# Kernel optimization log

Measured on AMD Instinct MI355X. Metric: run time of the kernel, lower is better.

## Reference

```python
"""One layer of a hybrid decoder trunk with parallel head groups (Hymba-style), followed by the final RMSNorm.

Inputs:
  x   (BATCH, SEQ, D_MODEL) float32  residual stream
  mem (BATCH, MEM_LEN, D_MODEL) float32  fixed memory tokens
  plus learned parameters (see setup_inputs).
Output: (BATCH, SEQ, D_MODEL).

Per layer:
  1. x += W_out( concat[ norm(dilated-window attention heads), norm(short gated conv channels) ] ),
     with both head groups cut from ONE combined input projection of rmsnorm(x).
  2. x += 4-head cross-attention from rmsnorm(x) into rmsnorm(mem).
  3. x += squared-ReLU MLP(rmsnorm(x)).
Then a final RMSNorm.
"""
import math
import jax, jax.numpy as jnp
from jax import lax

D_MODEL = 1024
BATCH = 8
SEQ = 4096
DEPTH = 1

MEM_LEN = 256
ATT_WIDTH = D_MODEL // 2
HEAD_DIM = 64
N_ATT_HEADS = ATT_WIDTH // HEAD_DIM
CONV_WIDTH = D_MODEL - ATT_WIDTH
CONV_K = 3
DILATED_PATTERNS = ((128, 1), (512, 4), (2048, 16))
N_MEM_HEADS = 4
MEM_HEAD_DIM = D_MODEL // N_MEM_HEADS
D_FF = 4 * D_MODEL
NORM_EPS = 1e-6
NEG_INF = -1e30
IN_COLS = 3 * ATT_WIDTH + 3 * CONV_WIDTH


def rms_norm(x, g):
    xf = x.astype(jnp.float32)
    y = xf * lax.rsqrt(jnp.mean(xf * xf, axis=-1, keepdims=True) + NORM_EPS)
    return (y * g.astype(jnp.float32)).astype(x.dtype)


def dilated_window_attention(q, k, v, window, dilation):
    """Causal dilated sliding-window attention, NoPE.
    q, k, v: (B, S, H, E). Query t attends to keys t - j*dilation, j = 0..window//dilation.
    Keys are gathered by stride: positions are regrouped by residue mod dilation, giving
    subsequences on which the pattern is a plain causal band of window//dilation steps,
    evaluated as banded blocks (current block + previous block).
    Returns output (B, S, H, E) and log softmax denominator (B, S, H) in float32."""
    b, s, h, e = q.shape
    steps = window // dilation
    span = steps * dilation
    s_pad = -(-s // span) * span
    nb = s_pad // span
    pad = ((0, 0), (0, s_pad - s), (0, 0), (0, 0))

    def blocks(t):
        return jnp.pad(t, pad).reshape(b, nb, steps, dilation, h, e)

    def with_prev(t):
        prev = jnp.pad(t, ((0, 0), (1, 0), (0, 0), (0, 0), (0, 0), (0, 0)))[:, :-1]
        return jnp.concatenate([prev, t], axis=2)

    qb = blocks(q)
    kk = with_prev(blocks(k))
    vv = with_prev(blocks(v))
    scale = 1.0 / math.sqrt(e)
    scores = jnp.einsum('bnqrhe,bnkrhe->bnrhqk', qb, kk).astype(jnp.float32) * scale
    i = jnp.arange(steps)[:, None]
    j = jnp.arange(2 * steps)[None, :]
    band = (j >= i) & (j <= i + steps)
    has_prev = (jnp.arange(nb) > 0)[:, None, None]
    valid = band[None] & (has_prev | (j[None] >= steps))
    scores = jnp.where(valid[None, :, None, None], scores, NEG_INF)
    lse = jax.nn.logsumexp(scores, axis=-1)
    p = jnp.exp(scores - lse[..., None]).astype(v.dtype)
    o = jnp.einsum('bnrhqk,bnkrhe->bnqrhe', p, vv)
    o = o.reshape(b, s_pad, h, e)[:, :s]
    lse = jnp.transpose(lse, (0, 1, 4, 2, 3)).reshape(b, s_pad, h)[:, :s]
    return o, lse


def short_gated_conv(bg, cg, xc, conv_w):
    """y = B * causal_depthwise_conv3(C * x); inputs (B, S, CONV_WIDTH), conv_w (CONV_K, CONV_WIDTH)."""
    u = cg * xc
    up = jnp.pad(u, ((0, 0), (CONV_K - 1, 0), (0, 0)))
    s = u.shape[1]
    conv = sum(up[:, tap:tap + s] * conv_w[tap] for tap in range(CONV_K))
    return bg * conv


def hybrid_mixer(h, w_in, conv_w, g_attn_out, g_conv_out, w_out):
    b, s, _ = h.shape
    proj = h @ w_in
    q, k, v, bg, cg, xc = jnp.split(proj, 6, axis=-1)
    q = q.reshape(b, s, N_ATT_HEADS, HEAD_DIM)
    k = k.reshape(b, s, N_ATT_HEADS, HEAD_DIM)
    v = v.reshape(b, s, N_ATT_HEADS, HEAD_DIM)
    outs, lses = [], []
    for window, dilation in DILATED_PATTERNS:
        o, lse = dilated_window_attention(q, k, v, window, dilation)
        outs.append(o)
        lses.append(lse)
    mix_w = jax.nn.softmax(jnp.stack(lses, axis=0), axis=0)
    attn = jnp.einsum('pbsh,pbshe->bshe', mix_w, jnp.stack(outs, axis=0).astype(jnp.float32))
    attn = attn.astype(h.dtype).reshape(b, s, ATT_WIDTH)
    conv = short_gated_conv(bg, cg, xc, conv_w)
    merged = jnp.concatenate([rms_norm(attn, g_attn_out), rms_norm(conv, g_conv_out)], axis=-1)
    return merged @ w_out


def memory_cross_attention(h, mem_n, w_q_mem, w_kv_mem, w_o_mem):
    b, s, _ = h.shape
    q = (h @ w_q_mem).reshape(b, s, N_MEM_HEADS, MEM_HEAD_DIM)
    kv = mem_n @ w_kv_mem
    k, v = jnp.split(kv, 2, axis=-1)
    k = k.reshape(b, MEM_LEN, N_MEM_HEADS, MEM_HEAD_DIM)
    v = v.reshape(b, MEM_LEN, N_MEM_HEADS, MEM_HEAD_DIM)
    scores = jnp.einsum('bshe,bmhe->bhsm', q, k).astype(jnp.float32) / math.sqrt(MEM_HEAD_DIM)
    p = jax.nn.softmax(scores, axis=-1).astype(v.dtype)
    o = jnp.einsum('bhsm,bmhe->bshe', p, v).reshape(b, s, D_MODEL)
    return o @ w_o_mem


def squared_relu_mlp(h, w_up, w_down):
    a = jax.nn.relu(h @ w_up)
    return (a * a) @ w_down


def setup_inputs(seed: int = 0) -> dict:
    key = jax.random.key(seed)
    ks = jax.random.split(key, 17)
    f32 = jnp.float32

    def dense(k, fan_in, shape, gain=1.0):
        return jax.random.normal(k, shape, f32) * (gain * fan_in ** -0.5)

    def gain(k, n):
        return 1.0 + 0.02 * jax.random.normal(k, (n,), f32)

    return {
        "x": jax.random.normal(ks[0], (BATCH, SEQ, D_MODEL), f32),
        "mem": jax.random.normal(ks[1], (BATCH, MEM_LEN, D_MODEL), f32),
        "g_mix": gain(ks[2], D_MODEL),
        "w_in": dense(ks[3], D_MODEL, (D_MODEL, IN_COLS)),
        "conv_w": dense(ks[4], CONV_K, (CONV_K, CONV_WIDTH)),
        "g_attn_out": gain(ks[5], ATT_WIDTH),
        "g_conv_out": gain(ks[6], CONV_WIDTH),
        "w_out": dense(ks[7], D_MODEL, (D_MODEL, D_MODEL), 0.5),
        "g_xattn": gain(ks[8], D_MODEL),
        "g_mem": gain(ks[9], D_MODEL),
        "w_q_mem": dense(ks[10], D_MODEL, (D_MODEL, D_MODEL)),
        "w_kv_mem": dense(ks[11], D_MODEL, (D_MODEL, 2 * D_MODEL)),
        "w_o_mem": dense(ks[12], D_MODEL, (D_MODEL, D_MODEL), 0.5),
        "g_mlp": gain(ks[13], D_MODEL),
        "w_up": dense(ks[14], D_MODEL, (D_MODEL, D_FF)),
        "w_down": dense(ks[15], D_FF, (D_FF, D_MODEL), 0.5),
        "g_final": gain(ks[16], D_MODEL),
    }


def reference(x, mem, g_mix, w_in, conv_w, g_attn_out, g_conv_out, w_out,
              g_xattn, g_mem, w_q_mem, w_kv_mem, w_o_mem,
              g_mlp, w_up, w_down, g_final):
    for _ in range(DEPTH):
        x = x + hybrid_mixer(rms_norm(x, g_mix), w_in, conv_w, g_attn_out, g_conv_out, w_out)
        x = x + memory_cross_attention(rms_norm(x, g_xattn), rms_norm(mem, g_mem),
                                       w_q_mem, w_kv_mem, w_o_mem)
        x = x + squared_relu_mlp(rms_norm(x, g_mlp), w_up, w_down)
    return rms_norm(x, g_final)
```

## Files before the change

kernel.hip:

```cpp
#include <hip/hip_runtime.h>
#include <hip/hip_cooperative_groups.h>
#include <cstdio>
#include <cstdint>
namespace cg = cooperative_groups;

#ifndef N_LAUNCHES
#define N_LAUNCHES 1
#endif
#ifndef NAIVE_ATTN
#define NAIVE_ATTN 0
#endif

namespace pg8 {
#define PG8_LAS __attribute__((address_space(3)))
typedef unsigned short bf16_t;
typedef short bf16x8 __attribute__((ext_vector_type(8)));
typedef float f32x4 __attribute__((ext_vector_type(4)));
typedef unsigned u32x4 __attribute__((ext_vector_type(4)));
constexpr int BM = 256, BK = 64, HALF = 128, HTB = HALF * BK * 2  , STAGE_BYTES = 8 * HTB, NXCD = 8, WGM = 8;

__host__ __device__ __forceinline__ int lds_byte(int r, int c) { const int st = (r >> 4) * 2 + (c >> 5), rr = r & 15, cc = c & 31, ob = rr * 64 + cc * 2; return st * 1024 + (ob ^ (((ob >> 9) & 1) << 5)); }
__host__ __device__ __forceinline__ void stage_rc(int b, int& R, int& C) { const int st = b / 1024, sb = b % 1024, swz = sb ^ (((sb >> 9) & 1) << 5); R = (st >> 1) * 16 + swz / 64; C = (st & 1) * 32 + (swz % 64) / 2; }
__host__ __device__ __forceinline__ int perm32(int rho) { const int n = rho >> 4, i = rho & 15; return 8 * (i >> 2) + 4 * n + (i & 3); }

// ... 25 lines not shown
#pragma unroll
    for (int ai = 0; ai < 2; ++ai)
#pragma unroll
        for (int m = 0; m < 4; ++m) { float s = (t[ai][m][0] + t[ai][m][1]) + (t[ai][m][2] + t[ai][m][3]); s += __shfl_xor(s, 16); s += __shfl_xor(s, 32); rs[ai][m] = 1.0f / sqrtf(s * (1.0f / 1024.0f) + 1e-6f); }
}
struct EpiStore {
    static constexpr bool PERM = true, AFTER_DRAIN = false;
    bf16_t* O; int ldc; int npn_scaled; float scale0;
    __device__ __forceinline__ void operator()(f32x4 (&acc)[2][2][4][2], const Unit& u, int wr, int wc, int fr, int fq) const {
        const int row0 = u.pm * BM + wr * 64 + fr, col0 = u.pn * BM + wc * 32 + 8 * fq;
        const float sc = (u.pn < npn_scaled) ? scale0 : 1.0f;
#pragma unroll
        for (int ai = 0; ai < 2; ++ai)
#pragma unroll
            for (int m = 0; m < 4; ++m) { bf16_t* rowp = O + (size_t)(row0 + ai * HALF + m * 16) * ldc + col0;
#pragma unroll
                for (int bj = 0; bj < 2; ++bj) *(u32x4*)(rowp + bj * HALF) = pack8(acc[ai][bj][m][0] * sc, acc[ai][bj][m][1] * sc); }
    }
};
template <bool BASE_BF16> struct EpiResid {
    static constexpr bool PERM = true, AFTER_DRAIN = false;
    const void* base; float* out; bf16_t* xb; float* SS;
    __device__ __forceinline__ void operator()(f32x4 (&acc)[2][2][4][2], const Unit& u, int wr, int wc, int fr, int fq) const {
        const int row0 = u.pm * BM + wr * 64 + fr, col0 = u.pn * BM + wc * 32 + 8 * fq;
#pragma unroll
        for (int ai = 0; ai < 2; ++ai) {
            u32x4 wb[4][2]; f32x4 fb[4][2][2];
#pragma unroll
            for (int m = 0; m < 4; ++m)
#pragma unroll
                for (int bj = 0; bj < 2; ++bj) { const size_t off = (size_t)(row0 + ai * HALF + m * 16) * 1024 + col0 + bj * HALF;
                    if (BASE_BF16) wb[m][bj] = *(const u32x4*)((const bf16_t*)base + off);
                    else { fb[m][bj][0] = *(const f32x4*)((const float*)base + off); fb[m][bj][1] = *(const f32x4*)((const float*)base + off + 4); } }
#pragma unroll
            for (int m = 0; m < 4; ++m) { const int row = row0 + ai * HALF + m * 16; float ss = 0.f;
#pragma unroll
                for (int bj = 0; bj < 2; ++bj) { const size_t off = (size_t)row * 1024 + col0 + bj * HALF;
                    f32x4 b0, b1;
                    if (BASE_BF16) { const u32x4 w = wb[m][bj];
                        b0 = (f32x4){__uint_as_float(w.x << 16), __uint_as_float(w.x & 0xffff0000u), __uint_as_float(w.y << 16), __uint_as_float(w.y & 0xffff0000u)};
                        b1 = (f32x4){__uint_as_float(w.z << 16), __uint_as_float(w.z & 0xffff0000u), __uint_as_float(w.w << 16), __uint_as_float(w.w & 0xffff0000u)}; }
                    else { b0 = fb[m][bj][0]; b1 = fb[m][bj][1]; }
                    const f32x4 v0 = acc[ai][bj][m][0] + b0, v1 = acc[ai][bj][m][1] + b1;
                    if (out) { *(f32x4*)(out + off) = v0; *(f32x4*)(out + off + 4) = v1; }
                    if (xb) *(u32x4*)(xb + off) = pack8(v0, v1);
                    ss += ((v0[0] * v0[0] + v0[1] * v0[1]) + (v0[2] * v0[2] + v0[3] * v0[3])) + ((v1[0] * v1[0] + v1[1] * v1[1]) + (v1[2] * v1[2] + v1[3] * v1[3])); }
                if (SS) { ss += __shfl_xor(ss, 16); ss += __shfl_xor(ss, 32); if (fq == 0) SS[(size_t)row * 16 + u.pn * 4 + wc] = ss; } }
            asm volatile("" ::: "memory");
        }
    }
};
struct EpiRelu2 {
    static constexpr bool PERM = true, AFTER_DRAIN = false;
    const float* SS; bf16_t* O;
    __device__ __forceinline__ void operator()(f32x4 (&acc)[2][2][4][2], const Unit& u, int wr, int wc, int fr, int fq) const {
        const int row0 = u.pm * BM + wr * 64 + fr, col0 = u.pn * BM + wc * 32 + 8 * fq;
        float rsv[2][4]; row_scales(SS, row0, fq, rsv);
#pragma unroll
        for (int ai = 0; ai < 2; ++ai)
#pragma unroll
            for (int m = 0; m < 4; ++m) { const int row = row0 + ai * HALF + m * 16;
                const float rs = rsv[ai][m];
                bf16_t* rowp = O + (size_t)row * 4096 + col0;
#pragma unroll
                for (int bj = 0; bj < 2; ++bj) { f32x4 v0 = acc[ai][bj][m][0] * rs, v1 = acc[ai][bj][m][1] * rs;
#pragma unroll
                    for (int e = 0; e < 4; ++e) { const float a = fmaxf(v0[e], 0.f), b = fmaxf(v1[e], 0.f); v0[e] = a * a; v1[e] = b * b; }
                    *(u32x4*)(rowp + bj * HALF) = pack8(v0, v1); } }
    }
};
struct EpiSoftmax {
    static constexpr bool PERM = true, AFTER_DRAIN = false;
    const float* SS; bf16_t* P; PG8_LAS float* xch;
    __device__ __forceinline__ void operator()(f32x4 (&acc)[2][2][4][2], const Unit& u, int wr, int wc, int fr, int fq) const {
        const int row0 = u.pm * BM + wr * 64 + fr, col0 = u.pn * BM + wc * 32 + 8 * fq;
        float mw[2][4];
        float rsv[2][4]; row_scales(SS, row0, fq, rsv);
#pragma unroll
        for (int ai = 0; ai < 2; ++ai)
#pragma unroll
            for (int m = 0; m < 4; ++m) { const int rl = ai * HALF + wr * 64 + m * 16 + fr;
                const float sc = rsv[ai][m] * (0.0625f * 1.4426950408889634f);
                float mx = -3.0e38f;
#pragma unroll
                for (int bj = 0; bj < 2; ++bj)
#pragma unroll
                    for (int n = 0; n < 2; ++n) { f32x4 v = acc[ai][bj][m][n] * sc; acc[ai][bj][m][n] = v; mx = fmaxf(mx, fmaxf(fmaxf(v[0], v[1]), fmaxf(v[2], v[3]))); }
                mx = fmaxf(mx, __shfl_xor(mx, 16)); mx = fmaxf(mx, __shfl_xor(mx, 32));
                float l = 0.f;
#pragma unroll
                for (int bj = 0; bj < 2; ++bj)
#pragma unroll
                    for (int n = 0; n < 2; ++n) { f32x4 v = acc[ai][bj][m][n];
#pragma unroll
                        for (int e = 0; e < 4; ++e) { v[e] = exp2f(v[e] - mx); l += v[e]; }
                        acc[ai][bj][m][n] = v; }
                l += __shfl_xor(l, 16); l += __shfl_xor(l, 32);
                mw[ai][m] = mx;
                if (fq == 0) { xch[rl * 8 + wc * 2] = mx; xch[rl * 8 + wc * 2 + 1] = l; } }
        asm volatile("s_waitcnt lgkmcnt(0)\n\ts_barrier" ::: "memory");
#pragma unroll
        for (int ai = 0; ai < 2; ++ai)
#pragma unroll
            for (int m = 0; m < 4; ++m) { const int row = row0 + ai * HALF + m * 16; const int rl = ai * HALF + wr * 64 + m * 16 + fr;
                const f32x4 x0 = *(const PG8_LAS f32x4*)(xch + rl * 8), x1 = *(const PG8_LAS f32x4*)(xch + rl * 8 + 4);
                const float M = fmaxf(fmaxf(x0[0], x0[2]), fmaxf(x1[0], x1[2]));
                const float L = (x0[1] * exp2f(x0[0] - M) + x0[3] * exp2f(x0[2] - M)) + (x1[1] * exp2f(x1[0] - M) + x1[3] * exp2f(x1[2] - M));
                const float fac = exp2f(mw[ai][m] - M) / L;
                bf16_t* rowp = P + (size_t)row * 1024 + col0;
#pragma unroll
                for (int bj = 0; bj < 2; ++bj) *(u32x4*)(rowp + bj * HALF) = pack8(acc[ai][bj][m][0] * fac, acc[ai][bj][m][1] * fac); }
        asm volatile("s_waitcnt lgkmcnt(0)" ::: "memory");
    }
};

struct EpiFinal {
// ... 147 lines not shown
                for (int m = 0; m < 4; ++m)
#pragma unroll
                    for (int n = 0; n < 2; ++n) acc[a][b][m][n] = (f32x4){0.f, 0.f, 0.f, 0.f};
        cur = nxt; cA = nA; cB = nB; ++ui;
        if constexpr (ALIGN_EPI) { if (wr == 1) PG8_BAR; }
    }
    PG8_WAIT_V(0);
    if constexpr (!ALIGN_EPI) { if (wr == 0) PG8_BAR; }
    PG8_BAR;
    if constexpr (Epi::AFTER_DRAIN) { E.fused(acc, cur, wr, wc, fr, fq, lds, wid, lane); S.done(cur); }
#undef PG8_SA
#undef PG8_SB
#undef PG8_STAGE
#undef PG8_LDA
#undef PG8_LDB
#undef PG8_MMA
#undef PG8_WAIT_V
#undef PG8_WAIT_L
#undef PG8_BAR
#undef PG8_SCHED
}}

struct SchedStd {
    pg8::StaticOrder so; const char* A; const char* B; size_t tA, tB, bstride; int bshift;
    __device__ __forceinline__ void init(const void* A_, int lda, const void* B_, int ldb, int M, int N, int G, int c, int bshift_ = 30, size_t bstride_ = 0) {
        so.init(M, N, G, c); A = (const char*)A_; B = (const char*)B_; tA = (size_t)256 * lda * 2; tB = (size_t)256 * ldb * 2; bshift = bshift_; bstride = bstride_; }
    __device__ __forceinline__ bool next(int i, pg8::Unit& u) const { if (!so.next(i, u)) return false; u.a = A + (size_t)u.pm * tA; u.b = B + (size_t)u.pn * tB + (size_t)(u.pm >> bshift) * bstride; return true; }
    __device__ __forceinline__ void a_ready(const pg8::Unit&) const {}
    __device__ __forceinline__ void done(const pg8::Unit&) const {}
};
struct SchedMt {
    int G, c; const char* KV; const char* WqS;
    __device__ __forceinline__ bool next(int i, pg8::Unit& u) const { const int L = i * G + c; if (L >= 128) return false; const int b = L >> 4, h = (L >> 2) & 3, pn = L & 3;
        u.pm = b * 4 + h; u.pn = pn; u.a = KV + ((size_t)(b * 256) * 2048 + h * 256) * 2; u.b = WqS + ((size_t)pn * 256 * 1024 + h * 256) * 2; return true; }
    __device__ __forceinline__ void a_ready(const pg8::Unit&) const {}
    __device__ __forceinline__ void done(const pg8::Unit&) const {}
};
struct SchedNt {
    int G, c; const char* KV; const char* WoT;
    __device__ __forceinline__ bool next(int i, pg8::Unit& u) const { const int L = i * G + ((c + G / 2) % G); if (L >= 128) return false; const int b = L >> 4, pmc = (L >> 2) & 3, h = L & 3;
        u.pm = b * 4 + pmc; u.pn = h; u.a = WoT + ((size_t)pmc * 256 * 1024 + h * 256) * 2; u.b = KV + ((size_t)(b * 256) * 2048 + 1024 + h * 256) * 2; return true; }
    __device__ __forceinline__ void a_ready(const pg8::Unit&) const {}
    __device__ __forceinline__ void done(const pg8::Unit&) const {}
};

constexpr int NB = 8, SEQ = 4096, DM = 1024, MTOK = NB * SEQ, MEMLEN = 256, MMEM = NB * MEMLEN, INC = 3072, FF = 4096, AW = 512;
constexpr float EPS = 1e-6f, LOG2E = 1.4426950408889634f;
constexpr int NWAVES = 8;
constexpr size_t MiB = 1u << 20;
constexpr size_t WS_WIN = 1 * MiB, WS_WOUT = 7 * MiB, WS_WQS = 9 * MiB, WS_WKV = 11 * MiB, WS_WO = 15 * MiB, WS_WUP = 17 * MiB, WS_WDN = 25 * MiB;
constexpr size_t WS_MEMN = 33 * MiB, WS_KV = 37 * MiB, WS_MT = 45 * MiB, WS_NT = 61 * MiB, WS_SS1 = 77 * MiB, WS_SS2 = 79 * MiB;
constexpr size_t WS_H1 = 96 * MiB;
constexpr size_t WS_PROJ = 160 * MiB;
constexpr size_t WS_MRG = 352 * MiB;
constexpr size_t WS_HID = 96 * MiB;
constexpr size_t WS_LSE = 82 * MiB;
constexpr size_t WS_OP01 = 96 * MiB;
constexpr size_t WS_OP2 = 416 * MiB;
constexpr size_t WS_END = 448 * MiB;
constexpr int RING_BYTES = 131072, XCH_OFF = RING_BYTES, LDS_BYTES = RING_BYTES + 8192 + 4096;

#define LAS __attribute__((address_space(3)))
typedef unsigned short bf16;
typedef float f32x4 __attribute__((ext_vector_type(4)));
typedef unsigned u32x4 __attribute__((ext_vector_type(4)));
typedef unsigned u32x2 __attribute__((ext_vector_type(2)));
#define LDS_WAIT() asm volatile("s_waitcnt lgkmcnt(0)" ::: "memory")
__device__ __forceinline__ unsigned f2bf(float f) { unsigned u = __builtin_bit_cast(unsigned, f); return (u + 0x7fffu + ((u >> 16) & 1u)) >> 16; }
__device__ __forceinline__ unsigned pk2(float lo, float hi) { return f2bf(lo) | (f2bf(hi) << 16); }
__device__ __forceinline__ float bf2f(unsigned v) { return __uint_as_float(v << 16); }
__device__ __forceinline__ float wave_sum(float v) {
#pragma unroll
    for (int o = 1; o < 64; o <<= 1) v += __shfl_xor(v, o);
    return v;
}

__device__ __forceinline__ void p0_transpose_item(const float* W, int K, int N, bf16* WT, const float* gain, LAS float* scr, int item, int lane) {
    const int nblk = N / 32, kb = item / nblk, nb = item % nblk, k0 = 64 * kb, n0 = 32 * nb;
    f32x4 v[8];
#pragma unroll
    for (int i = 0; i < 8; ++i) v[i] = *(const f32x4*)(W + (size_t)(k0 + 8 * i + (lane >> 3)) * N + n0 + 4 * (lane & 7));
#pragma unroll
    for (int i = 0; i < 8; ++i) { const int kk = 8 * i + (lane >> 3); const float g = gain ? gain[k0 + kk] : 1.0f; LAS float* d = scr + kk * 33 + 4 * (lane & 7);
        d[0] = v[i][0] * g; d[1] = v[i][1] * g; d[2] = v[i][2] * g; d[3] = v[i][3] * g; }
    LDS_WAIT(); asm volatile("" ::: "memory");
    const int c = lane & 7;
#pragma unroll
    for (int j = 0; j < 4; ++j) { const int n = (lane >> 3) + 8 * j; const LAS float* s = scr + (8 * c) * 33 + n;
        u32x4 o; o.x = pk2(s[0 * 33], s[1 * 33]); o.y = pk2(s[2 * 33], s[3 * 33]); o.z = pk2(s[4 * 33], s[5 * 33]); o.w = pk2(s[6 * 33], s[7 * 33]);
        *(u32x4*)(WT + (size_t)(n0 + n) * K + k0 + 8 * c) = o; }
    LDS_WAIT(); asm volatile("" ::: "memory");
}
__device__ __forceinline__ void rms_row_to_bf16(const float* xrow, const float* g, bf16* orow, int lane) {
    const f32x4* xr = (const f32x4*)xrow + lane; const f32x4* gr = (const f32x4*)g + lane;
    f32x4 v[4]; float s = 0.f;
#pragma unroll
    for (int j = 0; j < 4; ++j) { v[j] = xr[64 * j]; s += (v[j][0] * v[j][0] + v[j][1] * v[j][1]) + (v[j][2] * v[j][2] + v[j][3] * v[j][3]); }
    const float rs = 1.0f / sqrtf(wave_sum(s) * (1.0f / 1024.0f) + EPS);
    u32x2* o8 = (u32x2*)orow + lane;
#pragma unroll
    for (int j = 0; j < 4; ++j) { const f32x4 gv = gr[64 * j]; u32x2 o; o.x = pk2(v[j][0] * rs * gv[0], v[j][1] * rs * gv[1]); o.y = pk2(v[j][2] * rs * gv[2], v[j][3] * rs * gv[3]); o8[64 * j] = o; }
}

struct Args { const float* in[17]; float* out; unsigned char* ws; int ph_lo, ph_hi; };
enum { I_X = 0, I_MEM, I_GMIX, I_WIN, I_CONVW, I_GATT, I_GCONV, I_WOUT, I_GX, I_GMEM, I_WQ, I_WKV, I_WO, I_GMLP, I_WUP, I_WDN, I_GFIN };

__device__ __forceinline__ void p0_rows(const Args& a, int gw, int NGW, int lane) {
    const float* X = a.in[I_X]; const float* g = a.in[I_GMIX]; bf16* H1 = (bf16*)(a.ws + WS_H1);
    const f32x4* gr = (const f32x4*)g + lane;
#pragma unroll 1
    for (int m = gw; m < MTOK; m += 2 * NGW) {
        const int m2 = m + NGW; const bool has2 = m2 < MTOK;
// ... 143 lines not shown
#pragma unroll
                for (int i = 0; i < 16; ++i) { const unsigned y = (unsigned)(x + (i & 3) + 8 * (i >> 2)); pt[i] = (y <= rng) ? pt[i] : -1.0e30f; mx = fmaxf(mx, pt[i]); }
                mx = swap32_max(mx);
                const float mn = fmaxf(m_run, mx), f = exp2f(m_run - mn); m_run = mn;
                float rsum = 0.f;
#pragma unroll
                for (int i = 0; i < 16; ++i) { pt[i] = exp2f(pt[i] - mn); rsum += pt[i]; }
                l = l * f + rsum;
#pragma unroll
                for (int i = 0; i < 16; ++i) { o0[i] *= f; o1[i] *= f; }
#pragma unroll
                for (int j = 0; j < 4; ++j) *(LAS u32x4*)(vbuf + vw_off + j * 512) = vc[j];
                const bf16x8 pf0 = packp(pt, 0), pf1 = packp(pt, 8);
#pragma unroll
                for (int ks = 0; ks < 2; ++ks) {
                    const s16x4 a0 = vtr(vbuf + vr_off + ks * 1024), a1 = vtr(vbuf + vr_off + ks * 1024 + 512);
                    const s16x4 b0 = vtr(vbuf + vr_off + 2048 + ks * 1024), b1 = vtr(vbuf + vr_off + 2048 + ks * 1024 + 512);
                    const bf16x8 v0 = {a0[0], a0[1], a0[2], a0[3], a1[0], a1[1], a1[2], a1[3]}, v1 = {b0[0], b0[1], b0[2], b0[3], b1[0], b1[1], b1[2], b1[3]};
                    o0 = __builtin_amdgcn_mfma_f32_32x32x16_bf16(v0, ks ? pf1 : pf0, o0, 0, 0, 0);
                    o1 = __builtin_amdgcn_mfma_f32_32x32x16_bf16(v1, ks ? pf1 : pf0, o1, 0, 0, 0);
                }
            }
#undef P2_LOAD
        }
        l = swap32_sum(l);
        const float inv = 1.0f / l;
        float ss = 0.f;
#pragma unroll
        for (int i = 0; i < 16; ++i) { o0[i] *= inv; o1[i] *= inv; ss += o0[i] * o0[i] + o1[i] * o1[i]; }
        ss = swap32_sum(ss);
        LAS float* sq = ssq + (it & 1) * 256;
        if (hi == 0) sq[h * 32 + r32] = ss;
        __syncthreads();
        float tot = 0.f;
#pragma unroll
        for (int hh = 0; hh < 8; ++hh) tot += sq[hh * 32 + r32];
        const float rs = 1.0f / sqrtf(tot * (1.0f / 512.0f) + EPS);
        const size_t token = (size_t)b * SEQ + base_t + 16 * r32;
        bf16* mrow = merged + token * 1024 + h * 64 + 4 * hi;
        const float* gp = g_a + h * 64 + 4 * hi;
#pragma unroll
        for (int g4 = 0; g4 < 4; ++g4) {
            const f32x4 ga = *(const f32x4*)(gp + 8 * g4), gb = *(const f32x4*)(gp + 32 + 8 * g4);
            u32x2 wa, wb;
            wa.x = pg8::cvt_pk_bf16(o0[4 * g4] * rs * ga[0], o0[4 * g4 + 1] * rs * ga[1]); wa.y = pg8::cvt_pk_bf16(o0[4 * g4 + 2] * rs * ga[2], o0[4 * g4 + 3] * rs * ga[3]);
            wb.x = pg8::cvt_pk_bf16(o1[4 * g4] * rs * gb[0], o1[4 * g4 + 1] * rs * gb[1]); wb.y = pg8::cvt_pk_bf16(o1[4 * g4 + 2] * rs * gb[2], o1[4 * g4 + 3] * rs * gb[3]);
            *(u32x2*)(mrow + 8 * g4) = wa; *(u32x2*)(mrow + 32 + 8 * g4) = wb;
        }
#pragma unroll 1
        for (int k = 0; k < 4; ++k) conv_part(proj, conv_w, g_c, merged, (int)((size_t)b * SEQ + base_t + 16 * (wave * 4 + k)), lane);
    }
}

constexpr int P2_UNITS = 3072, P2_KIMG = 0, P2_VIMG = 49152;
struct P2Unit { const bf16* pb; int h, p, dil, r, m0; size_t tokbase; };
__device__ __forceinline__ P2Unit p2_decode(int L, const bf16* proj) {
    P2Unit u; const int xcd = L & 7, idx = L >> 3, b = idx / 48, rem = idx % 48, uu = rem & 15; u.p = rem >> 4; u.h = xcd;
    const int dsh = 2 * u.p; u.dil = 1 << dsh; const int chunk = uu & ((16 >> dsh) - 1); u.r = uu >> (4 - dsh); u.m0 = chunk * 256;
    u.pb = proj + (size_t)b * SEQ * INC; u.tokbase = (size_t)b * SEQ; return u;
}
__device__ __forceinline__ void p2a_attn(const bf16* proj, bf16* op01, bf16* op2, float* lse, LAS unsigned char* lds, int G, int bx, int wave, int tid) {
    const int lane = tid & 63, r32 = lane & 31, hi = lane >> 5;
    const int vr_off = (4 * hi + ((lane & 15) >> 2)) * 64 + ((lane >> 4) & 1) * 32 + (lane & 3) * 8;
    u32x4 kreg[6], vreg[6]; bf16x8 qn[4];
#define P2A_ISSUE(LL) do { const P2Unit un = p2_decode((LL), proj); \
        { const bf16* qrow = un.pb + (size_t)((un.m0 + 32 * wave + r32) * un.dil + un.r) * INC + un.h * 64 + hi * 8; \
          _Pragma("unroll") for (int d0 = 0; d0 < 4; ++d0) qn[d0] = *(const bf16x8*)(qrow + d0 * 16); } \
        _Pragma("unroll") for (int j = 0; j < 6; ++j) { const int q = tid + 512 * j, row = q >> 3, ch = q & 7; const int pos = max(un.m0 - 128 + row, 0); \
          const bf16* kp = un.pb + (size_t)(pos * un.dil + un.r) * INC + 512 + un.h * 64 + ch * 8; kreg[j] = *(const u32x4*)kp; vreg[j] = *(const u32x4*)(kp + 512); } } while (0)
    const int xcd_ = bx & 7, cl = bx >> 3;
    const bool g256 = (G == 256);
    const int ncl = g256 ? 32 : (G + 7 - xcd_) / 8;
    const int cnt = g256 ? (cl < 8 ? 9 : 13) : (384 - cl + ncl - 1) / ncl;
#define P2A_IDX(k) ((g256 && (k) >= 9) ? 288 + 24 * ((k) - 9) + (cl - 8) : ncl * (k) + cl)
    if (cnt > 0) P2A_ISSUE(P2A_IDX(0) * 8 + xcd_);
#pragma unroll 1
    for (int k = 0; k < cnt; ++k) {
        const int L = P2A_IDX(k) * 8 + xcd_;
        const P2Unit u = p2_decode(L, proj);
        __syncthreads();
#pragma unroll
        for (int j = 0; j < 6; ++j) { const int q = tid + 512 * j, row = q >> 3, ch = q & 7;
            *(LAS u32x4*)(lds + P2_KIMG + row * 128 + ((ch ^ (row & 7)) * 16)) = kreg[j];
            *(LAS u32x4*)(lds + P2_VIMG + (row >> 5) * 4096 + (ch >> 2) * 2048 + (row & 31) * 64 + (ch & 3) * 16) = vreg[j]; }
        bf16x8 qf[4];
#pragma unroll
        for (int d0 = 0; d0 < 4; ++d0) qf[d0] = qn[d0];
        __syncthreads();
        if (k + 1 < cnt) P2A_ISSUE(P2A_IDX(k + 1) * 8 + xcd_);
        f32x16 pt[5];
#pragma unroll
        for (int j = 0; j < 5; ++j) {
            const int kt = wave + j;
            if (u.m0 - 128 + 32 * kt >= 0) {
                const LAS unsigned char* kb = lds + P2_KIMG + kt * 4096 + r32 * 128;
#pragma unroll
                for (int i = 0; i < 16; ++i) pt[j][i] = 0.f;
                bf16x8 kf[4];
#pragma unroll
                for (int d0 = 0; d0 < 4; ++d0) kf[d0] = *(const LAS bf16x8*)(kb + (((2 * d0 + hi) ^ (r32 & 7)) * 16));
#pragma unroll
                for (int d0 = 0; d0 < 4; ++d0) pt[j] = __builtin_amdgcn_mfma_f32_32x32x16_bf16(kf[d0], qf[d0], pt[j], 0, 0, 0);
            } else {
#pragma unroll
                for (int i = 0; i < 16; ++i) pt[j][i] = -1.0e30f;
            }
        }
#pragma unroll
        for (int i = 0; i < 16; ++i) { const int kk = (i & 3) + 8 * (i >> 2) + 4 * hi;
            pt[0][i] = (kk >= r32) ? pt[0][i] : -1.0e30f;
            pt[4][i] = (kk <= r32) ? pt[4][i] : -1.0e30f; }
        float mxa = fmaxf(pt[0][0], pt[1][0]), mxb = fmaxf(pt[2][0], pt[3][0]), mxc = pt[4][0];
#pragma unroll
        for (int i = 1; i < 16; ++i) { mxa = fmaxf(mxa, fmaxf(pt[0][i], pt[1][i])); mxb = fmaxf(mxb, fmaxf(pt[2][i], pt[3][i])); mxc = fmaxf(mxc, pt[4][i]); }
        const float m_run = swap32_max(fmaxf(fmaxf(mxa, mxb), mxc));
        float la = 0.f, lb = 0.f;
#pragma unroll
        for (int j = 0; j < 5; ++j)
#pragma unroll
            for (int i = 0; i < 16; i += 2) { pt[j][i] = __builtin_amdgcn_exp2f(pt[j][i] - m_run); pt[j][i + 1] = __builtin_amdgcn_exp2f(pt[j][i + 1] - m_run); la += pt[j][i]; lb += pt[j][i + 1]; }
        float l = la + lb;
        f32x16 o0, o1;
#pragma unroll
        for (int i = 0; i < 16; ++i) { o0[i] = 0.f; o1[i] = 0.f; }
#pragma unroll
        for (int j = 0; j < 5; ++j) {
            const int kt = wave + j;
            if (u.m0 - 128 + 32 * kt >= 0) {
                const bf16x8 pf0 = packp(pt[j], 0), pf1 = packp(pt[j], 8);
                const LAS unsigned char* vb = lds + P2_VIMG + kt * 4096 + vr_off;
#pragma unroll
                for (int ks = 0; ks < 2; ++ks) {
                    const s16x4 a0 = vtr(vb + ks * 1024), a1 = vtr(vb + ks * 1024 + 512), b0 = vtr(vb + 2048 + ks * 1024), b1 = vtr(vb + 2048 + ks * 1024 + 512);
                    const bf16x8 v0 = {a0[0], a0[1], a0[2], a0[3], a1[0], a1[1], a1[2], a1[3]}, v1 = {b0[0], b0[1], b0[2], b0[3], b1[0], b1[1], b1[2], b1[3]};
                    o0 = __builtin_amdgcn_mfma_f32_32x32x16_bf16(v0, ks ? pf1 : pf0, o0, 0, 0, 0);
                    o1 = __builtin_amdgcn_mfma_f32_32x32x16_bf16(v1, ks ? pf1 : pf0, o1, 0, 0, 0);
                }
            }
        }
        l = swap32_sum(l);
        const float inv = 1.0f / l;
        const size_t token = u.tokbase + (size_t)(u.m0 + 32 * wave + r32) * u.dil + u.r;
        bf16* orow = (u.p == 2 ? op2 : op01 + (size_t)u.p * MTOK * AW) + token * AW + u.h * 64 + 4 * hi;
#pragma unroll
        for (int g4 = 0; g4 < 4; ++g4) {
            u32x2 wa, wb;
            wa.x = pg8::cvt_pk_bf16(o0[4 * g4] * inv, o0[4 * g4 + 1] * inv); wa.y = pg8::cvt_pk_bf16(o0[4 * g4 + 2] * inv, o0[4 * g4 + 3] * inv);
            wb.x = pg8::cvt_pk_bf16(o1[4 * g4] * inv, o1[4 * g4 + 1] * inv); wb.y = pg8::cvt_pk_bf16(o1[4 * g4 + 2] * inv, o1[4 * g4 + 3] * inv);
            *(u32x2*)(orow + 8 * g4) = wa; *(u32x2*)(orow + 32 + 8 * g4) = wb;
        }
        if (hi == 0) lse[((size_t)u.p * MTOK + token) * 8 + u.h] = m_run + __builtin_amdgcn_logf(l);
    }
#undef P2A_ISSUE
#undef P2A_IDX
}
__device__ __forceinline__ void p3_merge(const bf16* proj, const bf16* op01, const bf16* op2, const float* lse, const float* conv_w, const float* g_a, const float* g_c, bf16* merged, int gw, int NGW, int lane) {
#pragma unroll 1
    for (int token = gw; token < MTOK; token += NGW) {
        const int hh = lane >> 3, c0 = 8 * lane;
        const float l0 = lse[(size_t)token * 8 + hh], l1 = lse[((size_t)MTOK + token) * 8 + hh], l2 = lse[((size_t)2 * MTOK + token) * 8 + hh];
        const float mx = fmaxf(l0, fmaxf(l1, l2));
        float w0 = __builtin_amdgcn_exp2f(l0 - mx), w1 = __builtin_amdgcn_exp2f(l1 - mx), w2 = __builtin_amdgcn_exp2f(l2 - mx);
        const float winv = 1.0f / (w0 + w1 + w2); w0 *= winv; w1 *= winv; w2 *= winv;
        float a0[8], a1[8], a2[8];
        unpack8(*(const u32x4*)(op01 + (size_t)token * AW + c0), a0); unpack8(*(const u32x4*)(op01 + ((size_t)MTOK + token) * AW + c0), a1); unpack8(*(const u32x4*)(op2 + (size_t)token * AW + c0), a2);
        float y[8]; float ss = 0.f;
#pragma unroll
        for (int e = 0; e < 8; ++e) { y[e] = w0 * a0[e] + w1 * a1[e] + w2 * a2[e]; ss += y[e] * y[e]; }
        const float rs = 1.0f / sqrtf(wave_sum(ss) * (1.0f / 512.0f) + EPS);
        u32x4 o;
#pragma unroll
        for (int i = 0; i < 4; ++i) o[i] = pk2(y[2 * i] * rs * g_a[c0 + 2 * i], y[2 * i + 1] * rs * g_a[c0 + 2 * i + 1]);
        *(u32x4*)(merged + (size_t)token * 1024 + c0) = o;
        conv_part(proj, conv_w, g_c, merged, token, lane);
    }
}
__device__ __forceinline__ void p8_final(float* out, const float* g, int gw, int NGW, int lane) {
    for (int m = gw; m < MTOK; m += NGW) {
        f32x4* xr = (f32x4*)(out + (size_t)m * 1024) + lane; const f32x4* gr = (const f32x4*)g + lane;
        f32x4 v[4]; float s = 0.f;
#pragma unroll
        for (int j = 0; j < 4; ++j) { v[j] = xr[64 * j]; s += (v[j][0] * v[j][0] + v[j][1] * v[j][1]) + (v[j][2] * v[j][2] + v[j][3] * v[j][3]); }
        const float rs = 1.0f / sqrtf(wave_sum(s) * (1.0f / 1024.0f) + EPS);
#pragma unroll
        for (int j = 0; j < 4; ++j) xr[64 * j] = v[j] * rs * gr[64 * j];
    }
}

#define RLX_AGENT __ATOMIC_RELAXED, __HIP_MEMORY_SCOPE_AGENT
#define XB_TMO      128
#define XB_XCNT(j)  (256  + 64 * (j))
#define XB_XSUB(j)  (1280 + 64 * (j))
#define XB_XGEN(j)  (2304 + 64 * (j))
#define XB_TOP      3328
#define XB_TOPGEN   3392
#define XCD_BAR_WORDS 3456
#define XB_SPIN_CAP (1u << 18)

__device__ __forceinline__ unsigned xb_ld(unsigned* p)              { return __hip_atomic_load(p, __ATOMIC_RELAXED, __HIP_MEMORY_SCOPE_AGENT); }
__device__ __forceinline__ unsigned xb_add(unsigned* p, unsigned v) { return __hip_atomic_fetch_add(p, v, __ATOMIC_RELAXED, __HIP_MEMORY_SCOPE_AGENT); }
__device__ __forceinline__ unsigned xb_xcc_id() { return (unsigned)__builtin_amdgcn_s_getreg((3 << 11) | 20) & 0xFu; }
#define XB_SPIN(cond, bar) do { unsigned _sp = 0; while (cond) { __builtin_amdgcn_s_sleep(1); \
    if ((++_sp & 255u) == 0u) { if (xb_ld(&(bar)[XB_TMO])) break; if (_sp > XB_SPIN_CAP) { atomicAdd(&(bar)[XB_TMO], 1u); break; } } } } while (0)
// ... 60 lines not shown
    extern __shared__ __attribute__((aligned(16))) unsigned char lds_raw[];
    LAS unsigned char* lds = (LAS unsigned char*)lds_raw;
    const int wave = __builtin_amdgcn_readfirstlane((int)threadIdx.x >> 6);
#define LANE() ({ int t_ = threadIdx.x; asm volatile("" : "+v"(t_)); t_ & 63; })
    const int G = gridDim.x, bx = blockIdx.x;
    const int gw = bx * NWAVES + wave, NGW = G * NWAVES;
    unsigned char* ws = a.ws;
    const int lo = a.ph_lo, hi = a.ph_hi;
    if (lo < 0) cg::this_grid().sync();
    volatile LAS unsigned* MISC = (volatile LAS unsigned*)(lds + XCH_OFF + 8192);
    if (threadIdx.x < 64) MISC[threadIdx.x] = 0u;
    __syncthreads();
    XcdBarrier bar; bar.bar = (unsigned*)ws; bar.x = 0; bar.st = nullptr;
    if (hi - lo > 1) bar = xcd_barrier_post((unsigned*)ws, MISC + 8);
#define IN(k) (lo <= (k) && (k) < hi)
#define SEAM(k) do { if (IN(k) && IN((k) + 1)) xcd_barrier(bar); } while (0)
    bf16* const H1 = (bf16*)(ws + WS_H1); bf16* const PROJ = (bf16*)(ws + WS_PROJ); bf16* const MRG = (bf16*)(ws + WS_MRG); bf16* const HID = (bf16*)(ws + WS_HID);
    bf16* const KV = (bf16*)(ws + WS_KV); bf16* const MT = (bf16*)(ws + WS_MT); bf16* const NT = (bf16*)(ws + WS_NT);
    float* const SS1 = (float*)(ws + WS_SS1); float* const SS2 = (float*)(ws + WS_SS2);

    enum { PH_PRO = 0, PH_PROJ, PH_ATTN, PH_MERGE, PH_WOUT, PH_S, PH_PN, PH_UP, PH_DOWN, PH_FINAL };
    bf16* const OP01 = (bf16*)(ws + WS_OP01); bf16* const OP2 = (bf16*)(ws + WS_OP2); float* const LSE = (float*)(ws + WS_LSE);
    if (IN(PH_PRO)) for (int rep = 0; rep < NREP(PH_PRO); ++rep) { p0_prologue(a, lds, gw, NGW, wave, LANE()); __syncthreads(); }
    SEAM(PH_PRO);
    if (IN(PH_PROJ)) for (int rep = 0; rep < NREP(PH_PROJ); ++rep) {
        { pg8::Gemm g{1024, 1024, 1024}; SchedStd S; S.init(H1, 1024, ws + WS_WIN, 1024, MTOK, INC, G, bx); pg8::EpiStore E{PROJ, INC, 2, 0.125f * LOG2E};
          pg8::gemm_phase<pg8::EpiStore, SchedStd, true, true>(lds, g, S, E); }
    }
    SEAM(PH_PROJ);
    if (IN(PH_ATTN)) for (int rep = 0; rep < NREP(PH_ATTN); ++rep) {
        { pg8::Gemm g{1024, 1024, 1024}; SchedStd S; S.init(ws + WS_MEMN, 1024, ws + WS_WKV, 1024, MMEM, 2048, G, bx); pg8::EpiStore E{KV, 2048, 0, 1.0f};
          pg8::gemm_phase<pg8::EpiStore, SchedStd, true, true>(lds, g, S, E); }
        { int t_ = threadIdx.x; asm volatile("" : "+v"(t_)); p2a_attn(PROJ, OP01, OP2, LSE, lds, G, bx, wave, t_); }
    }
    SEAM(PH_ATTN);
    if (IN(PH_MERGE)) for (int rep = 0; rep < NREP(PH_MERGE); ++rep) {
        int k256 = 256; asm volatile("" : "+s"(k256));
        { pg8::Gemm g{k256, 2048, 1024}; SchedMt S{G, bx, (const char*)KV, (const char*)(ws + WS_WQS)}; pg8::EpiStore E{MT, 1024, 0, 1.0f};
          pg8::gemm_phase<pg8::EpiStore, SchedMt, true, true>(lds, g, S, E); }
        { pg8::Gemm g{k256, 1024, 2048}; SchedNt S{G, bx, (const char*)KV, (const char*)(ws + WS_WO)}; pg8::EpiStore E{NT, 1024, 0, 1.0f};
          pg8::gemm_phase<pg8::EpiStore, SchedNt, true, true>(lds, g, S, E); }
        p3_merge(PROJ, OP01, OP2, LSE, a.in[I_CONVW], a.in[I_GATT], a.in[I_GCONV], MRG, gw, NGW, LANE());
    }
    SEAM(PH_MERGE);
    if (IN(PH_WOUT)) for (int rep = 0; rep < NREP(PH_WOUT); ++rep) { pg8::Gemm g{1024, 1024, 1024}; SchedStd S; S.init(MRG, 1024, ws + WS_WOUT, 1024, MTOK, 1024, G, bx); pg8::EpiResid<false> E{a.in[I_X], nullptr, H1, SS1};
        pg8::gemm_phase<pg8::EpiResid<false>, SchedStd, true, true>(lds, g, S, E); }
    SEAM(PH_WOUT);
    if (IN(PH_S)) for (int rep = 0; rep < NREP(PH_S); ++rep) { pg8::Gemm g{1024, 1024, 1024}; SchedStd S; S.init(H1, 1024, MT, 1024, MTOK, 1024, G, bx, 4, (size_t)1024 * 1024 * 2); pg8::EpiSoftmax E{SS1, PROJ, (LAS float*)(lds + XCH_OFF)};
        pg8::gemm_phase<pg8::EpiSoftmax, SchedStd, true, true>(lds, g, S, E); }
    SEAM(PH_S);
    if (IN(PH_PN)) { pg8::Gemm g{1024, 1024, 1024}; SchedStd S; S.init(PROJ, 1024, NT, 1024, MTOK, 1024, G, bx, 4, (size_t)1024 * 1024 * 2); pg8::EpiResid<true> E{H1, nullptr, MRG, SS2};
        pg8::gemm_phase<pg8::EpiResid<true>, SchedStd, true, true>(lds, g, S, E); }
    SEAM(PH_PN);
    if (IN(PH_UP)) for (int rep = 0; rep < NREP(PH_UP); ++rep) { pg8::Gemm g{1024, 1024, 1024}; SchedStd S; S.init(MRG, 1024, ws + WS_WUP, 1024, MTOK, FF, G, bx); pg8::EpiRelu2 E{SS2, HID};
        pg8::gemm_phase<pg8::EpiRelu2, SchedStd, true, true>(lds, g, S, E); }
    SEAM(PH_UP);
    const bool fuse_final = (G == 256) && IN(PH_DOWN) && IN(PH_FINAL);
    if (IN(PH_DOWN)) { pg8::Gemm g{4096, 4096, 4096}; SchedStd S; S.init(HID, 4096, ws + WS_WDN, 4096, MTOK, 1024, G, bx);
        if (fuse_final) { pg8::EpiFinal E{MRG, a.out, a.in[I_GFIN], (unsigned*)(ws + WS_SS1), (unsigned*)ws + CW_PANEL, (LAS float*)(lds + XCH_OFF)};
            pg8::gemm_phase<pg8::EpiFinal, SchedStd, true, true>(lds, g, S, E); }
        else { pg8::EpiResid<true> E{MRG, a.out, nullptr, nullptr};
            pg8::gemm_phase<pg8::EpiResid<true>, SchedStd, true, true>(lds, g, S, E); } }
    if (!fuse_final) {
        SEAM(PH_DOWN);
        if (IN(PH_FINAL)) p8_final(a.out, a.in[I_GFIN], gw, NGW, LANE());
    }
#undef IN
#undef SEAM
}

extern "C" void kernel_launch(void* const* d_in, const int* in_sizes, int n_in, void* d_out, int out_size, void* d_ws, size_t ws_size, hipStream_t stream) {
    static int grid = 0;
    if (grid == 0) {
        if (n_in != 17 || in_sizes[0] != MTOK * DM || out_size != MTOK * DM || ws_size < WS_END) { fprintf(stderr, "kernel_launch: unexpected shapes (n_in %d, in0 %d, out %d, ws %zu); nothing launched\n", n_in, n_in > 0 ? in_sizes[0] : -1, out_size, ws_size); grid = -1; return; }
        int dev = 0, cus = 0, per_cu = 0;
        if (hipGetDevice(&dev) != hipSuccess || hipDeviceGetAttribute(&cus, hipDeviceAttributeMultiprocessorCount, dev) != hipSuccess) { grid = -1; return; }
        if (hipFuncSetAttribute((const void*)mega, hipFuncAttributeMaxDynamicSharedMemorySize, LDS_BYTES) != hipSuccess) { fprintf(stderr, "kernel_launch: hipFuncSetAttribute failed\n"); grid = -1; return; }
        if (hipOccupancyMaxActiveBlocksPerMultiprocessor(&per_cu, (const void*)mega, NWAVES * 64, LDS_BYTES) != hipSuccess || per_cu < 1) { fprintf(stderr, "kernel_launch: occupancy query says %d\n", per_cu); per_cu = 1; }
        (void)hipGetLastError();
        grid = cus * per_cu;
    }
    if (grid < 0) return;
    Args a{};
    for (int i = 0; i < 17; ++i) a.in[i] = (const float*)d_in[i];
    a.out = (float*)d_out; a.ws = (unsigned char*)d_ws;
#if N_LAUNCHES == 1
    if (hipMemsetAsync(d_ws, 0, 65536, stream) != hipSuccess) { fprintf(stderr, "kernel_launch: hipMemsetAsync failed\n"); return; }
    a.ph_lo = 0; a.ph_hi = NPHASE;
    void* args[] = {&a};
    hipError_t e = hipLaunchCooperativeKernel((const void*)mega, dim3(grid), dim3(NWAVES * 64), args, LDS_BYTES, stream);
    if (e != hipSuccess) fprintf(stderr, "kernel_launch: cooperative launch failed: %s (grid %d)\n", hipGetErrorString(e), grid);
#else
    for (int li = 0; li < NPHASE; ++li) { a.ph_lo = li; a.ph_hi = li + 1; hipLaunchKernelGGL(mega, dim3(grid), dim3(NWAVES * 64), LDS_BYTES, stream, a); }
#endif
}
```

Baseline: 1.187 ms.

## Pad hidden activation stride and stage attention Q/O through LDS for coalescing

The MLP hidden buffer now uses a padded row stride (4096+64) for both the up-projection epilogue and the down-projection A operand. This is meant to avoid channel or bank conflicts caused by power-of-two strides. Separately, the dilated attention phase now loads Q rows and writes output rows as full 16-byte, 8-lane-per-row coalesced accesses, going through a swizzled per-wave LDS staging area instead of using scattered per-lane 8-byte accesses. This costs extra LDS traffic and 32 KiB of LDS for staging, and the workspace map shifts by 6 MiB.

```diff
diff --git a/kernel.hip b/kernel.hip
--- a/kernel.hip
+++ b/kernel.hip
@@ -101,7 +101,7 @@
 };
 struct EpiRelu2 {
     static constexpr bool PERM = true, AFTER_DRAIN = false;
-    const float* SS; bf16_t* O;
+    const float* SS; bf16_t* O; int ldo;
     __device__ __forceinline__ void operator()(f32x4 (&acc)[2][2][4][2], const Unit& u, int wr, int wc, int fr, int fq) const {
         const int row0 = u.pm * BM + wr * 64 + fr, col0 = u.pn * BM + wc * 32 + 8 * fq;
         float rsv[2][4]; row_scales(SS, row0, fq, rsv);
@@ -110,7 +110,7 @@
 #pragma unroll
             for (int m = 0; m < 4; ++m) { const int row = row0 + ai * HALF + m * 16;
                 const float rs = rsv[ai][m];
-                bf16_t* rowp = O + (size_t)row * 4096 + col0;
+                bf16_t* rowp = O + (size_t)row * ldo + col0;
 #pragma unroll
                 for (int bj = 0; bj < 2; ++bj) { f32x4 v0 = acc[ai][bj][m][0] * rs, v1 = acc[ai][bj][m][1] * rs;
 #pragma unroll
@@ -364,12 +364,14 @@
 constexpr size_t WS_MEMN = 33 * MiB, WS_KV = 37 * MiB, WS_MT = 45 * MiB, WS_NT = 61 * MiB, WS_SS1 = 77 * MiB, WS_SS2 = 79 * MiB;
 constexpr size_t WS_H1 = 96 * MiB;
 constexpr size_t WS_PROJ = 160 * MiB;
-constexpr size_t WS_MRG = 352 * MiB;
+constexpr int HIDP = 4096 + 64;
+constexpr size_t WS_MRG = 358 * MiB;
 constexpr size_t WS_HID = 96 * MiB;
 constexpr size_t WS_LSE = 82 * MiB;
 constexpr size_t WS_OP01 = 96 * MiB;
-constexpr size_t WS_OP2 = 416 * MiB;
-constexpr size_t WS_END = 448 * MiB;
+constexpr size_t WS_OP2 = 422 * MiB;
+constexpr size_t WS_END = 454 * MiB;
+static_assert(WS_HID + (size_t)MTOK * HIDP * 2 <= WS_MRG && WS_MRG + (size_t)MTOK * 1024 * 2 <= WS_OP2 && WS_OP2 + (size_t)MTOK * AW * 2 <= WS_END, "d_ws map");
 constexpr int RING_BYTES = 131072, XCH_OFF = RING_BYTES, LDS_BYTES = RING_BYTES + 8192 + 4096;
 
 #define LAS __attribute__((address_space(3)))
@@ -619,7 +621,7 @@
     }
 }
 
-constexpr int P2_UNITS = 3072, P2_KIMG = 0, P2_VIMG = 49152;
+constexpr int P2_UNITS = 3072, P2_KIMG = 0, P2_VIMG = 49152, P2_STAGE = 98304;
 struct P2Unit { const bf16* pb; int h, p, dil, r, m0; size_t tokbase; };
 __device__ __forceinline__ P2Unit p2_decode(int L, const bf16* proj) {
     P2Unit u; const int xcd = L & 7, idx = L >> 3, b = idx / 48, rem = idx % 48, uu = rem & 15; u.p = rem >> 4; u.h = xcd;
@@ -629,10 +631,11 @@
 __device__ __forceinline__ void p2a_attn(const bf16* proj, bf16* op01, bf16* op2, float* lse, LAS unsigned char* lds, int G, int bx, int wave, int tid) {
     const int lane = tid & 63, r32 = lane & 31, hi = lane >> 5;
     const int vr_off = (4 * hi + ((lane & 15) >> 2)) * 64 + ((lane >> 4) & 1) * 32 + (lane & 3) * 8;
-    u32x4 kreg[6], vreg[6]; bf16x8 qn[4];
+    u32x4 kreg[6], vreg[6], qn[4];
+    LAS unsigned char* stage = lds + P2_STAGE + wave * 4096;
 #define P2A_ISSUE(LL) do { const P2Unit un = p2_decode((LL), proj); \
-        { const bf16* qrow = un.pb + (size_t)((un.m0 + 32 * wave + r32) * un.dil + un.r) * INC + un.h * 64 + hi * 8; \
-          _Pragma("unroll") for (int d0 = 0; d0 < 4; ++d0) qn[d0] = *(const bf16x8*)(qrow + d0 * 16); } \
+        _Pragma("unroll") for (int j = 0; j < 4; ++j) { const int row = (lane >> 3) + 8 * j; \
+          qn[j] = *(const u32x4*)(un.pb + (size_t)((un.m0 + 32 * wave + row) * un.dil + un.r) * INC + un.h * 64 + (lane & 7) * 8); } \
         _Pragma("unroll") for (int j = 0; j < 6; ++j) { const int q = tid + 512 * j, row = q >> 3, ch = q & 7; const int pos = max(un.m0 - 128 + row, 0); \
           const bf16* kp = un.pb + (size_t)(pos * un.dil + un.r) * INC + 512 + un.h * 64 + ch * 8; kreg[j] = *(const u32x4*)kp; vreg[j] = *(const u32x4*)(kp + 512); } } while (0)
     const int xcd_ = bx & 7, cl = bx >> 3;
@@ -650,9 +653,11 @@
         for (int j = 0; j < 6; ++j) { const int q = tid + 512 * j, row = q >> 3, ch = q & 7;
             *(LAS u32x4*)(lds + P2_KIMG + row * 128 + ((ch ^ (row & 7)) * 16)) = kreg[j];
             *(LAS u32x4*)(lds + P2_VIMG + (row >> 5) * 4096 + (ch >> 2) * 2048 + (row & 31) * 64 + (ch & 3) * 16) = vreg[j]; }
+#pragma unroll
+        for (int j = 0; j < 4; ++j) { const int row = (lane >> 3) + 8 * j; *(LAS u32x4*)(stage + row * 128 + (((lane & 7) ^ (row & 7)) * 16)) = qn[j]; }
         bf16x8 qf[4];
 #pragma unroll
-        for (int d0 = 0; d0 < 4; ++d0) qf[d0] = qn[d0];
+        for (int d0 = 0; d0 < 4; ++d0) qf[d0] = *(const LAS bf16x8*)(stage + r32 * 128 + (((2 * d0 + hi) ^ (r32 & 7)) * 16));
         __syncthreads();
         if (k + 1 < cnt) P2A_ISSUE(P2A_IDX(k + 1) * 8 + xcd_);
         f32x16 pt[5];
@@ -708,14 +713,19 @@
         l = swap32_sum(l);
         const float inv = 1.0f / l;
         const size_t token = u.tokbase + (size_t)(u.m0 + 32 * wave + r32) * u.dil + u.r;
-        bf16* orow = (u.p == 2 ? op2 : op01 + (size_t)u.p * MTOK * AW) + token * AW + u.h * 64 + 4 * hi;
+        bf16* obase = (u.p == 2 ? op2 : op01 + (size_t)u.p * MTOK * AW) + u.h * 64 + (lane & 7) * 8;
 #pragma unroll
         for (int g4 = 0; g4 < 4; ++g4) {
             u32x2 wa, wb;
             wa.x = pg8::cvt_pk_bf16(o0[4 * g4] * inv, o0[4 * g4 + 1] * inv); wa.y = pg8::cvt_pk_bf16(o0[4 * g4 + 2] * inv, o0[4 * g4 + 3] * inv);
             wb.x = pg8::cvt_pk_bf16(o1[4 * g4] * inv, o1[4 * g4 + 1] * inv); wb.y = pg8::cvt_pk_bf16(o1[4 * g4 + 2] * inv, o1[4 * g4 + 3] * inv);
-            *(u32x2*)(orow + 8 * g4) = wa; *(u32x2*)(orow + 32 + 8 * g4) = wb;
+            *(LAS u32x2*)(stage + r32 * 128 + ((g4 ^ (r32 & 7)) * 16) + 8 * hi) = wa;
+            *(LAS u32x2*)(stage + r32 * 128 + (((4 + g4) ^ (r32 & 7)) * 16) + 8 * hi) = wb;
         }
+#pragma unroll
+        for (int j = 0; j < 4; ++j) { const int row = (lane >> 3) + 8 * j;
+            const u32x4 v = *(const LAS u32x4*)(stage + row * 128 + (((lane & 7) ^ (row & 7)) * 16));
+            *(u32x4*)(obase + (u.tokbase + (size_t)(u.m0 + 32 * wave + row) * u.dil + u.r) * AW) = v; }
         if (hi == 0) lse[((size_t)u.p * MTOK + token) * 8 + u.h] = m_run + __builtin_amdgcn_logf(l);
     }
 #undef P2A_ISSUE
@@ -882,11 +892,11 @@
     if (IN(PH_PN)) { pg8::Gemm g{1024, 1024, 1024}; SchedStd S; S.init(PROJ, 1024, NT, 1024, MTOK, 1024, G, bx, 4, (size_t)1024 * 1024 * 2); pg8::EpiResid<true> E{H1, nullptr, MRG, SS2};
         pg8::gemm_phase<pg8::EpiResid<true>, SchedStd, true, true>(lds, g, S, E); }
     SEAM(PH_PN);
-    if (IN(PH_UP)) for (int rep = 0; rep < NREP(PH_UP); ++rep) { pg8::Gemm g{1024, 1024, 1024}; SchedStd S; S.init(MRG, 1024, ws + WS_WUP, 1024, MTOK, FF, G, bx); pg8::EpiRelu2 E{SS2, HID};
+    if (IN(PH_UP)) for (int rep = 0; rep < NREP(PH_UP); ++rep) { pg8::Gemm g{1024, 1024, 1024}; SchedStd S; S.init(MRG, 1024, ws + WS_WUP, 1024, MTOK, FF, G, bx); pg8::EpiRelu2 E{SS2, HID, HIDP};
         pg8::gemm_phase<pg8::EpiRelu2, SchedStd, true, true>(lds, g, S, E); }
     SEAM(PH_UP);
     const bool fuse_final = (G == 256) && IN(PH_DOWN) && IN(PH_FINAL);
-    if (IN(PH_DOWN)) { pg8::Gemm g{4096, 4096, 4096}; SchedStd S; S.init(HID, 4096, ws + WS_WDN, 4096, MTOK, 1024, G, bx);
+    if (IN(PH_DOWN)) { pg8::Gemm g{4096, HIDP, 4096}; SchedStd S; S.init(HID, HIDP, ws + WS_WDN, 4096, MTOK, 1024, G, bx);
         if (fuse_final) { pg8::EpiFinal E{MRG, a.out, a.in[I_GFIN], (unsigned*)(ws + WS_SS1), (unsigned*)ws + CW_PANEL, (LAS float*)(lds + XCH_OFF)};
             pg8::gemm_phase<pg8::EpiFinal, SchedStd, true, true>(lds, g, S, E); }
         else { pg8::EpiResid<true> E{MRG, a.out, nullptr, nullptr};
```

Measured after the change: 1.175 ms. About the same (-1.0%).
